# Kernel optimization log

Hardware: AMD Instinct MI355X
Metric: run time of the kernel (lower is better)

The kernel has to match this reference:

```python
import jax, jax.numpy as jnp
from jax import lax

D_MODEL = 1024
BATCH = 1
SEQ = 16384
DEPTH = 4

N_MIXERS = 4
N_MEM = 256
HEAD_DIM = 64
MEM_HEADS = 4
MEM_WIDTH = MEM_HEADS * HEAD_DIM
MLA_HEADS = 12
MLA_Q_LORA = 384
MLA_KV_LORA = 256
MLA_NOPE = 64
MLA_ROPE = 32
MLA_V = 64
ROPE_THETA = 10000.0
Q_BLOCK = 128
A_IN = MLA_Q_LORA + MLA_KV_LORA + MLA_ROPE + MEM_WIDTH
A_OUT = MLA_HEADS * MLA_V + MEM_WIDTH
DIL_GROUPS = ((128, 1), (512, 4), (2048, 16))
DIL_HEADS = 8
DIL_BLOCK = 64
DIL_QKV = len(DIL_GROUPS) * 3 * DIL_HEADS * HEAD_DIM
B_IN = DIL_QKV + MEM_WIDTH
B_OUT = DIL_HEADS * HEAD_DIM + MEM_WIDTH
ALIBI_MAX = 8.0
CONV_CH = 768
CONV_WIDTH = 31
C_IN = 2 * CONV_CH + MEM_WIDTH
C_OUT = CONV_CH + MEM_WIDTH
SC_CH = 768
SC_WIDTH = 3
D_IN = 3 * SC_CH + MEM_WIDTH
D_OUT = SC_CH + MEM_WIDTH
D_FF = 2816
EPS = 1e-6
NEG = -1e30


def _n_uses(m):
    return len(range(m, DEPTH, N_MIXERS))


def rms_norm(x, g):
    xf = x.astype(jnp.float32)
    y = xf * lax.rsqrt(jnp.mean(xf * xf, axis=-1, keepdims=True) + EPS)
    return (y * g.astype(jnp.float32)).astype(x.dtype)


def layer_norm(x, g, b):
    xf = x.astype(jnp.float32)
    mu = jnp.mean(xf, axis=-1, keepdims=True)
    var = jnp.mean(jnp.square(xf - mu), axis=-1, keepdims=True)
    y = (xf - mu) * lax.rsqrt(var + EPS)
    return (y * g.astype(jnp.float32) + b.astype(jnp.float32)).astype(x.dtype)


def swiglu(h, wg, wu, wd):
    return jnp.einsum('bsf,fd->bsd', jax.nn.silu(h @ wg) * (h @ wu), wd)


def depthwise_conv(u, w):
    width, ch = w.shape
    return lax.conv_general_dilated(
        u, w[:, None, :].astype(u.dtype), window_strides=(1,),
        padding=[(width // 2, width // 2)],
        dimension_numbers=('NWC', 'WIO', 'NWC'), feature_group_count=ch)


def alibi_slopes(n):
    return 2.0 ** (-ALIBI_MAX * (jnp.arange(n, dtype=jnp.float32) + 1.0) / n)


def apply_rope(t, cos, sin):
    if t.ndim == 4:
        cos, sin = cos[:, :, None, :], sin[:, :, None, :]
    half = t.shape[-1] // 2
    tf = t.astype(jnp.float32)
    t1, t2 = tf[..., :half], tf[..., half:]
    return jnp.concatenate([t1 * cos - t2 * sin, t1 * sin + t2 * cos], axis=-1).astype(t.dtype)


def memory_attention(q_mem, mem_n, w_kv):
    bsz, seq, _ = q_mem.shape
    kv = (mem_n @ w_kv).reshape(bsz, mem_n.shape[1], 2, MEM_HEADS, HEAD_DIM)
    k, v = kv[:, :, 0], kv[:, :, 1]
    q = q_mem.reshape(bsz, seq, MEM_HEADS, HEAD_DIM)
    s = jnp.einsum('bshd,bnhd->bhsn', q, k).astype(jnp.float32) * HEAD_DIM ** -0.5
    p = jax.nn.softmax(s, axis=-1).astype(v.dtype)
    return jnp.einsum('bhsn,bnhd->bshd', p, v).reshape(bsz, seq, MEM_WIDTH)


def mla_mixer(h, positions, w_in, q_g, kv_g, w_uq, w_ukv):
    bsz, seq, _ = h.shape
    z = h @ w_in
    o1 = MLA_Q_LORA
    o2 = o1 + MLA_KV_LORA
    o3 = o2 + MLA_ROPE
    c_q, c_kv, k_r, q_mem = z[..., :o1], z[..., o1:o2], z[..., o2:o3], z[..., o3:]
    half = MLA_ROPE // 2
    inv = ROPE_THETA ** (-jnp.arange(half, dtype=jnp.float32) / half)
    ang = positions.astype(jnp.float32)[..., None] * inv
    cos, sin = jnp.cos(ang), jnp.sin(ang)
    q = (rms_norm(c_q, q_g) @ w_uq).reshape(bsz, seq, MLA_HEADS, MLA_NOPE + MLA_ROPE)
    q_n, q_r = q[..., :MLA_NOPE], apply_rope(q[..., MLA_NOPE:], cos, sin)
    kv = (rms_norm(c_kv, kv_g) @ w_ukv).reshape(bsz, seq, MLA_HEADS, MLA_NOPE + MLA_V)
    k_n, v = kv[..., :MLA_NOPE], kv[..., MLA_NOPE:]
    k_r = apply_rope(k_r, cos, sin)
    scale = (MLA_NOPE + MLA_ROPE) ** -0.5
    nb = seq // Q_BLOCK
    qn_b = q_n.reshape(bsz, nb, Q_BLOCK, MLA_HEADS, MLA_NOPE).transpose(1, 0, 2, 3, 4)
    qr_b = q_r.reshape(bsz, nb, Q_BLOCK, MLA_HEADS, MLA_ROPE).transpose(1, 0, 2, 3, 4)

    def block(args):
        qn, qr = args
        s = (jnp.einsum('bqhd,bkhd->bhqk', qn, k_n)
             + jnp.einsum('bqhr,bkr->bhqk', qr, k_r)).astype(jnp.float32) * scale
        p = jax.nn.softmax(s, axis=-1).astype(v.dtype)
        return jnp.einsum('bhqk,bkhd->bqhd', p, v)

    o = lax.map(block, (qn_b, qr_b))
    o = o.transpose(1, 0, 2, 3, 4).reshape(bsz, seq, MLA_HEADS * MLA_V)
    return o, q_mem


def dilated_group(q, k, v, dilation, half, slopes):
    bsz, seq, nh, dh = q.shape
    sub_len = seq // dilation
    nb = -(-sub_len // DIL_BLOCK)
    lp = nb * DIL_BLOCK

    def sub(t):
        return t.reshape(bsz, sub_len, dilation, nh, dh).transpose(0, 2, 1, 3, 4)

    qs = jnp.pad(sub(q), ((0, 0), (0, 0), (0, lp - sub_len), (0, 0), (0, 0)))
    qs = qs.reshape(bsz, dilation, nb, DIL_BLOCK, nh, dh)

    def kv_blocks(t):
        t = jnp.pad(sub(t), ((0, 0), (0, 0), (DIL_BLOCK, lp - sub_len + DIL_BLOCK), (0, 0), (0, 0)))
        t = t.reshape(bsz, dilation, nb + 2, DIL_BLOCK, nh, dh)
        return jnp.concatenate([t[:, :, :-2], t[:, :, 1:-1], t[:, :, 2:]], axis=3)

    kb, vb = kv_blocks(k), kv_blocks(v)
    qi = jnp.arange(DIL_BLOCK)
    kj = jnp.arange(3 * DIL_BLOCK)
    rel = kj[None, :] - DIL_BLOCK - qi[:, None]
    key_idx = jnp.arange(nb)[:, None] * DIL_BLOCK - DIL_BLOCK + kj[None, :]
    mask = (jnp.abs(rel) <= half)[None] & ((key_idx >= 0) & (key_idx < sub_len))[:, None, :]
    dist = (jnp.abs(rel) * dilation).astype(jnp.float32)
    s = jnp.einsum('brnqhd,brnkhd->brnhqk', qs, kb).astype(jnp.float32) * dh ** -0.5
    s = s - slopes[:, None, None] * dist
    s = jnp.where(mask[:, None], s, NEG)
    lse = jax.nn.logsumexp(s, axis=-1)
    p = jnp.exp(s - lse[..., None]).astype(v.dtype)
    o = jnp.einsum('brnhqk,brnkhd->brnqhd', p, vb)
    o = o.reshape(bsz, dilation, lp, nh, dh)[:, :, :sub_len]
    o = o.transpose(0, 2, 1, 3, 4).reshape(bsz, seq, nh, dh)
    lse = lse.transpose(0, 1, 2, 4, 3).reshape(bsz, dilation, lp, nh)[:, :, :sub_len]
    lse = lse.transpose(0, 2, 1, 3).reshape(bsz, seq, nh)
    return o, lse


def dilated_mixer(h, w_in):
    bsz, seq, _ = h.shape
    z = h @ w_in
    n_g = len(DIL_GROUPS)
    zd = z[..., :DIL_QKV].reshape(bsz, seq, n_g, 3, DIL_HEADS, HEAD_DIM)
    q_mem = z[..., DIL_QKV:]
    slopes = alibi_slopes(n_g * DIL_HEADS).reshape(n_g, DIL_HEADS)
    outs, lses = [], []
    for g, (window, dilation) in enumerate(DIL_GROUPS):
        o, l = dilated_group(zd[:, :, g, 0], zd[:, :, g, 1], zd[:, :, g, 2],
                             dilation, window // (2 * dilation), slopes[g])
        outs.append(o)
        lses.append(l)
    wts = jax.nn.softmax(jnp.stack(lses, axis=0), axis=0)
    o = jnp.einsum('gbsh,gbshd->bshd', wts.astype(outs[0].dtype), jnp.stack(outs, axis=0))
    return o.reshape(bsz, seq, DIL_HEADS * HEAD_DIM), q_mem


def conformer_conv_mixer(h, w_in, conv_w, conv_b, ln_g, ln_b):
    z = h @ w_in
    a, gate, q_mem = z[..., :CONV_CH], z[..., CONV_CH:2 * CONV_CH], z[..., 2 * CONV_CH:]
    u = a * jax.nn.sigmoid(gate)
    u = depthwise_conv(u, conv_w) + conv_b
    u = jax.nn.silu(layer_norm(u, ln_g, ln_b))
    return u, q_mem


def short_conv_mixer(h, w_in, conv_w):
    z = h @ w_in
    bg, cg = z[..., :SC_CH], z[..., SC_CH:2 * SC_CH]
    hx, q_mem = z[..., 2 * SC_CH:3 * SC_CH], z[..., 3 * SC_CH:]
    return bg * depthwise_conv(cg * hx, conv_w), q_mem


def setup_inputs(seed: int = 0) -> dict:
    key = jax.random.key(seed)
    ks = jax.random.split(key, 32)
    f32 = jnp.float32

    def w(k, shape, fan_in):
        return jax.random.normal(k, shape, f32) * fan_in ** -0.5

    def gain(k, shape):
        return 1.0 + 0.05 * jax.random.normal(k, shape, f32)

    na, nb_, nc, nd = _n_uses(0), _n_uses(1), _n_uses(2), _n_uses(3)
    offset = jax.random.randint(ks[2], (BATCH, 1), 0, 4096, dtype=jnp.int32)
    positions = offset + jnp.arange(SEQ, dtype=jnp.int32)[None, :]
    return {
        "x": jax.random.normal(ks[0], (BATCH, SEQ, D_MODEL), f32),
        "mem": jax.random.normal(ks[1], (BATCH, N_MEM, D_MODEL), f32),
        "positions": positions,
        "norm_g": gain(ks[3], (DEPTH, 7, D_MODEL)),
        "ffn_w_gate": w(ks[4], (DEPTH, 2, D_MODEL, D_FF), D_MODEL),
        "ffn_w_up": w(ks[5], (DEPTH, 2, D_MODEL, D_FF), D_MODEL),
        "ffn_w_down": w(ks[6], (DEPTH, 2, D_FF, D_MODEL), D_FF),
        "mem_w_kv": w(ks[7], (DEPTH, D_MODEL, 2 * MEM_WIDTH), D_MODEL),
        "a_w_in": w(ks[8], (na, D_MODEL, A_IN), D_MODEL),
        "a_q_norm": gain(ks[9], (na, MLA_Q_LORA)),
        "a_kv_norm": gain(ks[10], (na, MLA_KV_LORA)),
        "a_w_uq": w(ks[11], (na, MLA_Q_LORA, MLA_HEADS * (MLA_NOPE + MLA_ROPE)), MLA_Q_LORA),
        "a_w_ukv": w(ks[12], (na, MLA_KV_LORA, MLA_HEADS * (MLA_NOPE + MLA_V)), MLA_KV_LORA),
        "a_w_out": w(ks[13], (na, A_OUT, D_MODEL), A_OUT),
        "b_w_in": w(ks[14], (nb_, D_MODEL, B_IN), D_MODEL),
        "b_w_out": w(ks[15], (nb_, B_OUT, D_MODEL), B_OUT),
        "c_w_in": w(ks[16], (nc, D_MODEL, C_IN), D_MODEL),
        "c_conv_w": w(ks[17], (nc, CONV_WIDTH, CONV_CH), CONV_WIDTH),
        "c_conv_b": 0.02 * jax.random.normal(ks[18], (nc, CONV_CH), f32),
        "c_ln_g": gain(ks[19], (nc, CONV_CH)),
        "c_ln_b": 0.02 * jax.random.normal(ks[20], (nc, CONV_CH), f32),
        "c_w_out": w(ks[21], (nc, C_OUT, D_MODEL), C_OUT),
        "d_w_in": w(ks[22], (nd, D_MODEL, D_IN), D_MODEL),
        "d_conv_w": w(ks[23], (nd, SC_WIDTH, SC_CH), SC_WIDTH),
        "d_w_out": w(ks[24], (nd, D_OUT, D_MODEL), D_OUT),
    }


def reference(x, mem, positions, norm_g, ffn_w_gate, ffn_w_up, ffn_w_down, mem_w_kv,
              a_w_in, a_q_norm, a_kv_norm, a_w_uq, a_w_ukv, a_w_out,
              b_w_in, b_w_out,
              c_w_in, c_conv_w, c_conv_b, c_ln_g, c_ln_b, c_w_out,
              d_w_in, d_conv_w, d_w_out):
    for i in range(DEPTH):
        g = norm_g[i]
        h = rms_norm(x, g[0])
        x = x + 0.5 * rms_norm(swiglu(h, ffn_w_gate[i, 0], ffn_w_up[i, 0], ffn_w_down[i, 0]), g[1])
        h = rms_norm(x, g[2])
        m, j = i % N_MIXERS, i // N_MIXERS
        if m == 0:
            o, q_mem = mla_mixer(h, positions, a_w_in[j], a_q_norm[j], a_kv_norm[j], a_w_uq[j], a_w_ukv[j])
            w_out = a_w_out[j]
        elif m == 1:
            o, q_mem = dilated_mixer(h, b_w_in[j])
            w_out = b_w_out[j]
        elif m == 2:
            o, q_mem = conformer_conv_mixer(h, c_w_in[j], c_conv_w[j], c_conv_b[j], c_ln_g[j], c_ln_b[j])
            w_out = c_w_out[j]
        else:
            o, q_mem = short_conv_mixer(h, d_w_in[j], d_conv_w[j])
            w_out = d_w_out[j]
        mo = memory_attention(q_mem, rms_norm(mem, g[6]), mem_w_kv[i])
# ... rest of the reference not shown
```

## Files before the change

### kernel.hip

```cpp
#include <hip/hip_runtime.h>
#include <hip/hip_cooperative_groups.h>
#include <cstdio>
#include <cstdint>
namespace cg = cooperative_groups;

#ifndef MK_MULTI_LAUNCH
#define MK_MULTI_LAUNCH 0
#endif

#define LAS __attribute__((address_space(3)))
typedef unsigned short bf16_t;
typedef short bf16x8 __attribute__((ext_vector_type(8)));
typedef short s16x4 __attribute__((ext_vector_type(4)));
typedef float f32x2 __attribute__((ext_vector_type(2)));
typedef float f32x4 __attribute__((ext_vector_type(4)));
typedef float f32x16 __attribute__((ext_vector_type(16)));
typedef unsigned u32x2 __attribute__((ext_vector_type(2)));
typedef unsigned u32x4 __attribute__((ext_vector_type(4)));
typedef __bf16 bf2_t __attribute__((ext_vector_type(2)));
#define DI __device__ __forceinline__

constexpr int S = 16384, DM = 1024, FF = 2816;
constexpr float EPS = 1e-6f;
constexpr float LOG2E = 1.4426950408889634f;
constexpr int NWAVES = 8, NTHREADS = 512;
constexpr int LDS_BYTES = 147456;

constexpr size_t MiB = 1ull << 20;
constexpr size_t WS_CS = 0;
constexpr size_t WS_RINVQ = 2 * MiB;
constexpr size_t WS_RINVK = 2 * MiB + 65536;
constexpr size_t WS_MEMK = 2 * MiB + 131072;
constexpr size_t WS_MEMVT = 2 * MiB + 262144;
constexpr size_t WS_MEMN = 2 * MiB + 524288;
constexpr size_t WS_KR = 3 * MiB;
constexpr size_t WS_LSE = 4 * MiB;
constexpr size_t WS_WGU = 6 * MiB;
constexpr size_t WS_WD = 28 * MiB;
constexpr size_t WS_WIN = 39 * MiB;
constexpr size_t WS_WOUT = 49 * MiB;
constexpr size_t WS_WUQ = 51 * MiB;
constexpr size_t WS_WUKV = 52 * MiB;
constexpr size_t WS_WMKV = 53 * MiB;
constexpr size_t WS_HB = 54 * MiB;
constexpr size_t WS_CAT = 86 * MiB;
constexpr size_t WS_AUX = 118 * MiB;
constexpr size_t WS_Z = 166 * MiB;
constexpr size_t WS_END = 318 * MiB;
constexpr size_t ZO_Y = 88 * MiB, ZO_Q = 32 * MiB, ZO_KN = 72 * MiB, ZO_VT = 96 * MiB;

enum { K_P0 = 0, K_PREP, K_MEMKV, K_GU, K_DOWN, K_ROW, K_INPROJ, K_MLASTAT, K_MEMATT, K_UPQ, K_UPK, K_UPV, K_MLAATT, K_DILATT, K_MERGE, K_CONV, K_SCONV, K_OUTPROJ };
struct OpTable { unsigned v[96]; int n; };
constexpr OpTable make_ops() {
    OpTable t{}; int n = 0;
    auto add = [&](int k, int L, int f, int sync) { t.v[n++] = (unsigned)k | ((unsigned)L << 8) | ((unsigned)f << 16) | ((unsigned)sync << 24); };
    add(K_P0, 0, 0, 0); add(K_PREP, 0, 0, 1);
    for (int L = 0; L < 4; ++L) {
        add(K_MEMKV, L, 0, 0); add(K_GU, L, 0, 1); add(K_DOWN, L, 0, 1); add(K_ROW, L, 0, 1);
        add(K_INPROJ, L, 0, 1);
        if (L == 0) { add(K_MLASTAT, L, 0, 0); add(K_MEMATT, L, 0, 1); add(K_UPQ, L, 0, 0); add(K_UPK, L, 0, 0); add(K_UPV, L, 0, 1); add(K_MLAATT, L, 0, 1); }
        if (L == 1) { add(K_DILATT, L, 0, 0); add(K_MEMATT, L, 0, 1); add(K_MERGE, L, 0, 1); }
        if (L == 2) { add(K_CONV, L, 0, 0); add(K_MEMATT, L, 0, 1); }
        if (L == 3) { add(K_SCONV, L, 0, 0); add(K_MEMATT, L, 0, 1); }
        add(K_OUTPROJ, L, 0, 1); add(K_ROW, L, 1, 1);
        add(K_GU, L, 1, 1); add(K_DOWN, L, 1, 1);
        if (L < 3) { add(K_ROW, L, 2, 0); add(K_PREP, L + 1, 0, 1); } else add(K_ROW, L, 2, 1);
    }
    t.n = n; return t;
}
constexpr OpTable H_OPS = make_ops();
__constant__ OpTable D_OPS = make_ops();

__constant__ float INVF[16] = {1.000000000e+00f, 5.623413324e-01f, 3.162277639e-01f, 1.778279394e-01f, 1.000000015e-01f, 5.623413250e-02f, 3.162277490e-02f, 1.778279431e-02f,
                               9.999999776e-03f, 5.623413250e-03f, 3.162277630e-03f, 1.778279431e-03f, 1.000000047e-03f, 5.623413017e-04f, 3.162277571e-04f, 1.778279402e-04f};

DI unsigned pk2(float lo, float hi) { f32x2 v = {lo, hi}; bf2_t r = __builtin_convertvector(v, bf2_t); return __builtin_bit_cast(unsigned, r); }
DI float bf2f(unsigned short b) { return __uint_as_float(((unsigned)b) << 16); }
DI float bflo(unsigned w) { return __uint_as_float(w << 16); }
DI float bfhi(unsigned w) { return __uint_as_float(w & 0xffff0000u); }
DI float wave_sum(float v) {
#pragma unroll
    for (int o = 1; o < 64; o <<= 1) v += __shfl_xor(v, o);
    return v;
}
DI float fexp2(float x) { return __builtin_amdgcn_exp2f(x); }
DI float frcp(float x) { return __builtin_amdgcn_rcpf(x); }
DI float silu_f(float g) { return g * frcp(1.f + fexp2(-g * LOG2E)); }
DI float sigmoid_f(float g) { return frcp(1.f + fexp2(-g * LOG2E)); }

namespace pg8 {
constexpr int BM = 256, BK = 64, HALF = 128, HTB = HALF * BK * 2, STAGE_BYTES = 8 * HTB, NXCD = 8, WGM = 8;
DI int lds_byte(int r, int c) { const int st = (r >> 4) * 2 + (c >> 5), rr = r & 15, cc = c & 31, ob = rr * 64 + cc * 2; return st * 1024 + (ob ^ (((ob >> 9) & 1) << 5)); }
DI void stage_rc(int b, int& R, int& C) { const int st = b / 1024, sb = b % 1024, swz = sb ^ (((sb >> 9) & 1) << 5); R = (st >> 1) * 16 + swz / 64; C = (st & 1) * 32 + (swz % 64) / 2; }
DI int perm32(int rho) { const int n = rho >> 4, i = rho & 15; return 8 * (i >> 2) + 4 * n + (i & 3); }

struct Unit { int pm, pn; };
struct Gemm { const bf16_t* A; const bf16_t* Bt; int M, N, K, lda, ldb; };

struct StaticOrder {
    int nM, nN, nwg, G, c;
    DI void init(int M, int N, int G_, int c_) { nM = M / BM; nN = N / BM; nwg = nM * nN; G = G_; c = c_; }
    DI bool next(int i, Unit& u) const {
        const long L = (long)i * G + c; if (L >= nwg) return false;
        int wgid = (int)L; { const int q = nwg / NXCD, r = nwg % NXCD, xcd = wgid % NXCD, off = wgid / NXCD; wgid = (xcd < r ? xcd * (q + 1) : r * (q + 1) + (xcd - r) * q) + off; }
        const int nig = WGM * nN, gid = wgid / nig, fm = gid * WGM, gsz = (nM - fm) < WGM ? (nM - fm) : WGM;
        u.pm = fm + ((wgid % nig) % gsz); u.pn = (wgid % nig) / gsz; return true;
    }
};


struct EpiF32 {
    static constexpr bool PERM = false;
    float* O; int ldc;
    DI void operator()(const f32x4 (&acc)[2][2][4][2], const Unit& u, int wr, int wc, int fr, int fq) const {
        const int row0 = u.pm * BM + wr * 64 + fr, col0 = u.pn * BM + wc * 32 + 4 * fq;
#pragma unroll
        for (int ai = 0; ai < 2; ++ai)
#pragma unroll
            for (int m = 0; m < 4; ++m) { float* rowp = O + (size_t)(row0 + ai * HALF + m * 16) * ldc + col0;
// ... 202 lines not shown
            for (int b = 0; b < 2; ++b)
#pragma unroll
                for (int m = 0; m < 4; ++m)
#pragma unroll
                    for (int n = 0; n < 2; ++n) acc[a][b][m][n] = (f32x4){0.f, 0.f, 0.f, 0.f};
        cur = nxt; cA = nA; cB = nB; ++ui;
        if (wr == 1) PG8_BAR;
    }
    PG8_WAIT_V(0);
    PG8_BAR;
#undef PG8_SA
#undef PG8_SB
#undef PG8_STAGE
#undef PG8_LDA
#undef PG8_LDB
#undef PG8_MMA
#undef PG8_WAIT_V
#undef PG8_WAIT_L
#undef PG8_BAR
#undef PG8_SCHED
}
}

#define MFMA32(a, b, c) __builtin_amdgcn_mfma_f32_32x32x16_bf16((a), (b), (c), 0, 0, 0)
template <int KS, class SF>
DI void attn_tile(const LAS unsigned char* Kt, const int kstr, const LAS unsigned char* Vt, const int vstr,
                  const bf16x8 (&qf)[KS], f32x16 (&o)[2], float& m, float& l, const int l32, const int hl, SF sf) {
    f32x16 st[2];
#pragma unroll
    for (int kb = 0; kb < 2; ++kb) {
        f32x16 a;
#pragma unroll
        for (int i = 0; i < 16; ++i) a[i] = 0.f;
        const LAS unsigned char* kp = Kt + (32 * kb + l32) * kstr + 16 * hl;
#pragma unroll
        for (int s = 0; s < KS; ++s) a = MFMA32(*(const LAS bf16x8*)(kp + 32 * s), qf[s], a);
        st[kb] = a;
    }
    float mx = -INFINITY;
#pragma unroll
    for (int kb = 0; kb < 2; ++kb)
#pragma unroll
        for (int j = 0; j < 16; ++j) { const float v = sf(st[kb][j], 32 * kb + (j & 3) + 8 * (j >> 2) + 4 * hl); st[kb][j] = v; mx = fmaxf(mx, v); }
    mx = fmaxf(mx, __shfl_xor(mx, 32));
    const float mn = fmaxf(m, mx);
    const float ms = (mn == -INFINITY) ? 0.f : mn;
    const float alpha = fexp2(m - ms);
    float ps = 0.f;
#pragma unroll
    for (int kb = 0; kb < 2; ++kb)
#pragma unroll
        for (int j = 0; j < 16; ++j) { const float p = fexp2(st[kb][j] - ms); st[kb][j] = p; ps += p; }
    ps += __shfl_xor(ps, 32);
    l = l * alpha + ps; m = mn;
#pragma unroll
    for (int db = 0; db < 2; ++db)
#pragma unroll
        for (int i = 0; i < 16; ++i) o[db][i] *= alpha;
#pragma unroll
    for (int kb = 0; kb < 2; ++kb)
#pragma unroll
        for (int s2 = 0; s2 < 2; ++s2) {
            u32x4 pw;
            pw.x = pk2(st[kb][8 * s2 + 0], st[kb][8 * s2 + 1]); pw.y = pk2(st[kb][8 * s2 + 2], st[kb][8 * s2 + 3]);
            pw.z = pk2(st[kb][8 * s2 + 4], st[kb][8 * s2 + 5]); pw.w = pk2(st[kb][8 * s2 + 6], st[kb][8 * s2 + 7]);
            const bf16x8 pb = __builtin_bit_cast(bf16x8, pw);
#pragma unroll
            for (int db = 0; db < 2; ++db) {
                const LAS unsigned char* vp = Vt + (32 * db + l32) * vstr + (32 * kb + 16 * s2 + 4 * hl) * 2;
                const s16x4 lo = *(const LAS s16x4*)vp, hi = *(const LAS s16x4*)(vp + 16);
                const bf16x8 va = __builtin_shufflevector(lo, hi, 0, 1, 2, 3, 4, 5, 6, 7);
                o[db] = MFMA32(va, pb, o[db]);
            }
        }
}
DI void attn_store(bf16_t* orow, const f32x16 (&o)[2], const float inv, const int hl) {
#pragma unroll
    for (int db = 0; db < 2; ++db)
#pragma unroll
        for (int gq = 0; gq < 4; ++gq) { u32x2 w; w.x = pk2(o[db][4 * gq] * inv, o[db][4 * gq + 1] * inv); w.y = pk2(o[db][4 * gq + 2] * inv, o[db][4 * gq + 3] * inv);
            *(u32x2*)(orow + 32 * db + 8 * gq + 4 * hl) = w; }
}

struct Args { const void* in[25]; float* out; unsigned char* ws; int lo, hi; };

DI void row_op(const float* xin, float* xout, const float* Y, const float* gA, const float sc, const float* gB, bf16_t* hb, const int lane) {
    f32x4 v[4];
#pragma unroll
    for (int j = 0; j < 4; ++j) v[j] = ((const f32x4*)xin)[lane + 64 * j];
    if (Y) {
        f32x4 y[4]; float ss = 0.f;
#pragma unroll
        for (int j = 0; j < 4; ++j) { y[j] = ((const f32x4*)Y)[lane + 64 * j]; ss += (y[j][0] * y[j][0] + y[j][1] * y[j][1]) + (y[j][2] * y[j][2] + y[j][3] * y[j][3]); }
        ss = wave_sum(ss);
        const float ri = sc / sqrtf(ss * (1.f / 1024.f) + EPS);
#pragma unroll
        for (int j = 0; j < 4; ++j) { const f32x4 gv = ((const f32x4*)gA)[lane + 64 * j]; v[j] += y[j] * gv * ri; }
    }
    if (xout) {
#pragma unroll
        for (int j = 0; j < 4; ++j) ((f32x4*)xout)[lane + 64 * j] = v[j];
    }
    if (gB) {
        float ss = 0.f;
#pragma unroll
        for (int j = 0; j < 4; ++j) ss += (v[j][0] * v[j][0] + v[j][1] * v[j][1]) + (v[j][2] * v[j][2] + v[j][3] * v[j][3]);
        ss = wave_sum(ss);
        const float ri = 1.f / sqrtf(ss * (1.f / 1024.f) + EPS);
#pragma unroll
        for (int j = 0; j < 4; ++j) { const f32x4 gv = ((const f32x4*)gB)[lane + 64 * j]; const f32x4 ov = v[j] * gv * ri;
            u32x2 w; w.x = pk2(ov[0], ov[1]); w.y = pk2(ov[2], ov[3]); ((u32x2*)hb)[lane + 64 * j] = w; }
    }
}

DI int map_row(const int kind, const int nr) {
    if (kind == 0) return nr;
    if (kind == 1) return 256 * (nr >> 7) + (nr & 127);
    const int h = nr >> 7, w = nr & 127; return (w < 64) ? 64 * h + w : 768 + 64 * h + (w - 64);
}
DI void xpose_seg(const float* W, const int ldw, const int K, const int col0, const int ncols, bf16_t* WT, const int ldt, const int drow0, const int kind,
                  const float* gain, LAS float* scr, int& base, const int gw, const int NGW, const int lane) {
    const int nblk = ncols >> 5, nitems = (K >> 6) * nblk;
    int start = (gw - (base % NGW) + NGW) % NGW;
    for (int it = start; it < nitems; it += NGW) {
        const int kb = it / nblk, nb = it - kb * nblk, k0 = 64 * kb, n0 = 32 * nb;
#pragma unroll 8
        for (int i = 0; i < 32; ++i) { const int kk = 2 * i + (lane >> 5); float w = W[(size_t)(k0 + kk) * ldw + col0 + n0 + (lane & 31)]; if (gain) w *= gain[k0 + kk]; scr[kk * 33 + (lane & 31)] = w; }
        asm volatile("s_waitcnt lgkmcnt(0)" ::: "memory");
        const int c = lane & 7;
#pragma unroll
        for (int j = 0; j < 4; ++j) { const int n = (lane >> 3) + 8 * j; const LAS float* s = scr + (8 * c) * 33 + n;
            u32x4 o; o.x = pk2(s[0 * 33], s[1 * 33]); o.y = pk2(s[2 * 33], s[3 * 33]); o.z = pk2(s[4 * 33], s[5 * 33]); o.w = pk2(s[6 * 33], s[7 * 33]);
            *(u32x4*)(WT + (size_t)(drow0 + map_row(kind, n0 + n)) * ldt + k0 + 8 * c) = o; }
        asm volatile("s_waitcnt lgkmcnt(0)" ::: "memory");
    }
    base += nitems;
}

__global__ void __launch_bounds__(NTHREADS, 2) fwd_megakernel(Args args) {
    extern __shared__ __attribute__((aligned(16))) unsigned char lds_raw[];
    LAS unsigned char* lds = (LAS unsigned char*)lds_raw;
    cg::grid_group grid = cg::this_grid();
    const int G = gridDim.x;
    const int wave_s = __builtin_amdgcn_readfirstlane((int)(threadIdx.x >> 6));
#define xres (args.out)
#define in_x ((const float*)args.in[0])
#define in_mem ((const float*)args.in[1])
#define in_pos ((const int*)args.in[2])
#define norm_g ((const float*)args.in[3])
#define CS ((f32x2*)(ws + WS_CS))
#define RINVQ ((float*)(ws + WS_RINVQ))
#define RINVK ((float*)(ws + WS_RINVK))
#define MEMK ((bf16_t*)(ws + WS_MEMK))
#define MEMVT ((bf16_t*)(ws + WS_MEMVT))
#define MEMN ((bf16_t*)(ws + WS_MEMN))
#define KR ((bf16_t*)(ws + WS_KR))
#define LSE ((float*)(ws + WS_LSE))
#define WGU ((bf16_t*)(ws + WS_WGU))
#define WD ((bf16_t*)(ws + WS_WD))
#define WIN ((bf16_t*)(ws + WS_WIN))
#define WOUT ((bf16_t*)(ws + WS_WOUT))
#define WUQ ((bf16_t*)(ws + WS_WUQ))
#define WUKV ((bf16_t*)(ws + WS_WUKV))
#define WMKV ((bf16_t*)(ws + WS_WMKV))
#define HB ((bf16_t*)(ws + WS_HB))
#define CAT ((bf16_t*)(ws + WS_CAT))
#define OG ((bf16_t*)(ws + WS_AUX))
#define Z ((bf16_t*)(ws + WS_Z))
#define Y ((float*)(ws + WS_Z + ZO_Y))
#define QB ((bf16_t*)(ws + WS_Z + ZO_Q))
#define KN ((bf16_t*)(ws + WS_Z + ZO_KN))
#define VT ((bf16_t*)(ws + WS_Z + ZO_VT))

    for (int opi = args.lo; opi < args.hi; ++opi) {
        int lane; asm volatile("v_mbcnt_lo_u32_b32 %0, -1, 0\n\tv_mbcnt_hi_u32_b32 %0, -1, %0" : "=v"(lane));
        int bx = blockIdx.x; asm volatile("" : "+s"(bx));
        unsigned char* ws = args.ws; asm volatile("" : "+s"(ws));
        const int wave = wave_s, tid = wave * 64 + lane;
        const int gw = bx * NWAVES + wave, NGW = G * NWAVES;
#define l32 (lane & 31)
#define hl (lane >> 5)
        const unsigned op = D_OPS.v[opi];
        const int kind = op & 255, L = (op >> 8) & 255, f = (op >> 16) & 255, dosync = (op >> 24) & 1;
        switch (kind) {
        case K_P0: {
            for (int r = gw; r < S; r += NGW) row_op(in_x + (size_t)r * DM, xres + (size_t)r * DM, nullptr, nullptr, 0.f, norm_g, HB + (size_t)r * DM, lane);
            for (int idx = bx * NTHREADS + tid; idx < S * 16; idx += G * NTHREADS) {
                const int t = idx >> 4, i = idx & 15;
                const float ang = (float)in_pos[t] * INVF[i];
                const float kf = rintf(ang * 0.15915494309189535f);
                const float rr = (float)((double)ang - (double)kf * 6.283185307179586);
                CS[idx] = (f32x2){cosf(rr), sinf(rr)};
            }
        } break;
        case K_PREP: {
            for (int r = gw; r < 256; r += NGW) row_op(in_mem + (size_t)r * DM, nullptr, nullptr, nullptr, 0.f, norm_g + (size_t)(L * 7 + 6) * DM, MEMN + (size_t)r * DM, lane);
            LAS float* scr = (LAS float*)(lds + wave * 16384);
            int base = 0;
            for (int ff = 0; ff < 2; ++ff) {
                const float* wg = (const float*)args.in[4] + (size_t)(L * 2 + ff) * DM * FF;
                const float* wu = (const float*)args.in[5] + (size_t)(L * 2 + ff) * DM * FF;
                const float* wd = (const float*)args.in[6] + (size_t)(L * 2 + ff) * FF * DM;
                xpose_seg(wg, FF, DM, 0, FF, WGU + (size_t)ff * 5632 * DM, DM, 0, 1, nullptr, scr, base, gw, NGW, lane);
                xpose_seg(wu, FF, DM, 0, FF, WGU + (size_t)ff * 5632 * DM, DM, 128, 1, nullptr, scr, base, gw, NGW, lane);
                xpose_seg(wd, DM, FF, 0, DM, WD + (size_t)ff * DM * FF, FF, 0, 0, nullptr, scr, base, gw, NGW, lane);
            }
            xpose_seg((const float*)args.in[7] + (size_t)L * DM * 512, 512, DM, 0, 512, WMKV, DM, 0, 0, nullptr, scr, base, gw, NGW, lane);
            if (L == 0) {
                xpose_seg((const float*)args.in[8], 928, DM, 0, 928, WIN, DM, 0, 0, nullptr, scr, base, gw, NGW, lane);
                xpose_seg((const float*)args.in[11], 1152, 384, 0, 1152, WUQ, 384, 0, 0, (const float*)args.in[9], scr, base, gw, NGW, lane);
                xpose_seg((const float*)args.in[12], 1536, 256, 0, 1536, WUKV, 256, 0, 2, (const float*)args.in[10], scr, base, gw, NGW, lane);
                xpose_seg((const float*)args.in[13], DM, DM, 0, DM, WOUT, DM, 0, 0, nullptr, scr, base, gw, NGW, lane);
                for (int idx = bx * NTHREADS + tid; idx < (96 * 1024 + 128 * 384) / 8; idx += G * NTHREADS) {
                    unsigned z0 = 0u; asm volatile("" : "+v"(z0));
                    const u32x4 zz = {z0, z0, z0, z0};
                    if (idx < 96 * 1024 / 8) *(u32x4*)(WIN + (size_t)928 * DM + (size_t)idx * 8) = zz;
                    else *(u32x4*)(WUQ + (size_t)1152 * 384 + (size_t)(idx - 96 * 1024 / 8) * 8) = zz;
                }
            } else if (L == 1) {
                xpose_seg((const float*)args.in[14], 4864, DM, 0, 4864, WIN, DM, 0, 0, nullptr, scr, base, gw, NGW, lane);
                xpose_seg((const float*)args.in[15], DM, 768, 0, DM, WOUT, 768, 0, 0, nullptr, scr, base, gw, NGW, lane);
            } else if (L == 2) {
                const float* w = (const float*)args.in[16];
                xpose_seg(w, 1792, DM, 0, 768, WIN, DM, 0, 1, nullptr, scr, base, gw, NGW, lane);
                xpose_seg(w, 1792, DM, 768, 768, WIN, DM, 128, 1, nullptr, scr, base, gw, NGW, lane);
                xpose_seg(w, 1792, DM, 1536, 256, WIN, DM, 1536, 0, nullptr, scr, base, gw, NGW, lane);
                xpose_seg((const float*)args.in[21], DM, DM, 0, DM, WOUT, DM, 0, 0, nullptr, scr, base, gw, NGW, lane);
// ... 224 lines not shown
                    if (t >= 0 && t < S) v = *(const u32x4*)(Z + (size_t)t * 1024 + 8 * c);
                    *(LAS u32x4*)(lds + rr * RSTR + 16 * c) = v;
                }
                __syncthreads();
                int cgx = tid & 255; asm volatile("" : "+v"(cgx));
                const int th = wave >> 2;
                float v[3][8], s1[8], s2[8];
#pragma unroll
                for (int k = 0; k < 3; ++k) {
                    const int c = cgx + 256 * k;
                    float wj[31];
                    const float* cwp = cw + c; asm volatile("" : "+v"(cwp));
#pragma unroll
                    for (int j = 0; j < 31; ++j) wj[j] = cwp[j * 768];
                    const float bias = cb[c];
                    float acc[8];
#pragma unroll
                    for (int o = 0; o < 8; ++o) acc[o] = bias;
#pragma unroll
                    for (int i = 0; i < 38; ++i) {
                        const float xv = bf2f(*(const LAS bf16_t*)(lds + (th * 8 + i) * RSTR + 2 * c));
#pragma unroll
                        for (int o = 0; o < 8; ++o) { if (i - o >= 0 && i - o < 31) acc[o] += wj[i - o] * xv; }
                        if ((i & 7) == 7) asm volatile("" ::: "memory");
                    }
#pragma unroll
                    for (int o = 0; o < 8; ++o) v[k][o] = acc[o];
                    asm volatile("" ::: "memory");
                }
#pragma unroll
                for (int o = 0; o < 8; ++o) { s1[o] = (v[0][o] + v[1][o]) + v[2][o]; s2[o] = (v[0][o] * v[0][o] + v[1][o] * v[1][o]) + v[2][o] * v[2][o]; }
#pragma unroll
                for (int o = 0; o < 8; ++o) { s1[o] = wave_sum(s1[o]); s2[o] = wave_sum(s2[o]); }
                if (lane == 0) {
#pragma unroll
                    for (int o = 0; o < 8; ++o) { red[wave * 16 + o] = s1[o]; red[wave * 16 + 8 + o] = s2[o]; }
                }
                __syncthreads();
#pragma unroll
                for (int o = 0; o < 8; ++o) {
                    const float a = (red[(th * 4 + 0) * 16 + o] + red[(th * 4 + 1) * 16 + o]) + (red[(th * 4 + 2) * 16 + o] + red[(th * 4 + 3) * 16 + o]);
                    const float q = (red[(th * 4 + 0) * 16 + 8 + o] + red[(th * 4 + 1) * 16 + 8 + o]) + (red[(th * 4 + 2) * 16 + 8 + o] + red[(th * 4 + 3) * 16 + 8 + o]);
                    const float mean = a * (1.f / 768.f);
                    const float var = fmaxf(q * (1.f / 768.f) - mean * mean, 0.f);
                    s1[o] = mean; s2[o] = 1.f / sqrtf(var + EPS);
                }
#pragma unroll
                for (int k = 0; k < 3; ++k) {
                    const int c = cgx + 256 * k;
                    const float gg = lng[c], bb = lnb[c];
#pragma unroll
                    for (int o = 0; o < 8; ++o) {
                        const float yv = (v[k][o] - s1[o]) * s2[o] * gg + bb;
                        CAT[(size_t)(t0 + th * 8 + o) * 1024 + c] = (bf16_t)(pk2(silu_f(yv), 0.f) & 0xffffu);
                    }
                }
                __syncthreads();
            }
        } break;
        case K_SCONV: {
            const float* dw = (const float*)args.in[23];
            for (int idx = bx * NTHREADS + tid; idx < S * 96; idx += G * NTHREADS) {
                const int t = idx / 96, c = idx - t * 96;
                const bf16_t* zr = Z + (size_t)t * 1792;
                const u32x4 bg = *(const u32x4*)(zr + 8 * c);
                const u32x4 v0 = *(const u32x4*)(zr + 768 + 8 * c);
                u32x4 vm = {0u, 0u, 0u, 0u}, vp = {0u, 0u, 0u, 0u};
                if (t > 0) vm = *(const u32x4*)(zr - 1792 + 768 + 8 * c);
                if (t < S - 1) vp = *(const u32x4*)(zr + 1792 + 768 + 8 * c);
                const f32x4 wa0 = *(const f32x4*)(dw + 8 * c), wa1 = *(const f32x4*)(dw + 8 * c + 4);
                const f32x4 wb0 = *(const f32x4*)(dw + 768 + 8 * c), wb1 = *(const f32x4*)(dw + 768 + 8 * c + 4);
                const f32x4 wc0 = *(const f32x4*)(dw + 1536 + 8 * c), wc1 = *(const f32x4*)(dw + 1536 + 8 * c + 4);
                u32x4 w;
                w.x = pk2(bflo(bg.x) * (wa0[0] * bflo(vm.x) + wb0[0] * bflo(v0.x) + wc0[0] * bflo(vp.x)), bfhi(bg.x) * (wa0[1] * bfhi(vm.x) + wb0[1] * bfhi(v0.x) + wc0[1] * bfhi(vp.x)));
                w.y = pk2(bflo(bg.y) * (wa0[2] * bflo(vm.y) + wb0[2] * bflo(v0.y) + wc0[2] * bflo(vp.y)), bfhi(bg.y) * (wa0[3] * bfhi(vm.y) + wb0[3] * bfhi(v0.y) + wc0[3] * bfhi(vp.y)));
                w.z = pk2(bflo(bg.z) * (wa1[0] * bflo(vm.z) + wb1[0] * bflo(v0.z) + wc1[0] * bflo(vp.z)), bfhi(bg.z) * (wa1[1] * bfhi(vm.z) + wb1[1] * bfhi(v0.z) + wc1[1] * bfhi(vp.z)));
                w.w = pk2(bflo(bg.w) * (wa1[2] * bflo(vm.w) + wb1[2] * bflo(v0.w) + wc1[2] * bflo(vp.w)), bfhi(bg.w) * (wa1[3] * bfhi(vm.w) + wb1[3] * bfhi(v0.w) + wc1[3] * bfhi(vp.w)));
                *(u32x4*)(CAT + (size_t)t * 1024 + 8 * c) = w;
            }
        } break;
        default: break;
        }
        __syncthreads();
        if (dosync && opi + 1 < args.hi) grid.sync();
    }
}

extern "C" void kernel_launch(void* const* d_in, const int* in_sizes, int n_in, void* d_out, int out_size, void* d_ws, size_t ws_size, hipStream_t stream) {
    static int grid = 0;
    if (grid == 0) {
        if (n_in != 25 || out_size != S * DM || ws_size < WS_END) { fprintf(stderr, "kernel_launch: unexpected shapes (n_in %d, out %d, ws %zu < %zu)\n", n_in, out_size, ws_size, (size_t)WS_END); grid = -1; return; }
        int dev = 0, cus = 0, per_cu = 0;
        if (hipGetDevice(&dev) != hipSuccess || hipDeviceGetAttribute(&cus, hipDeviceAttributeMultiprocessorCount, dev) != hipSuccess) { grid = -1; return; }
        if (hipFuncSetAttribute((const void*)fwd_megakernel, hipFuncAttributeMaxDynamicSharedMemorySize, LDS_BYTES) != hipSuccess) { fprintf(stderr, "kernel_launch: hipFuncSetAttribute failed\n"); grid = -1; return; }
        if (hipOccupancyMaxActiveBlocksPerMultiprocessor(&per_cu, (const void*)fwd_megakernel, NTHREADS, LDS_BYTES) != hipSuccess || per_cu < 1) { fprintf(stderr, "kernel_launch: occupancy query says %d\n", per_cu); per_cu = 1; }
        (void)hipGetLastError();
        grid = cus * per_cu;
    }
    if (grid < 0) return;
    Args a{};
    for (int i = 0; i < 25; ++i) a.in[i] = d_in[i];
    a.out = (float*)d_out; a.ws = (unsigned char*)d_ws;
#if MK_MULTI_LAUNCH
    int lo = 0;
    for (int i = 0; i < H_OPS.n; ++i) {
        if ((H_OPS.v[i] >> 24) & 1u) { a.lo = lo; a.hi = i + 1; hipLaunchKernelGGL(fwd_megakernel, dim3(grid), dim3(NTHREADS), LDS_BYTES, stream, a); lo = i + 1; }
    }
#else
    a.lo = 0; a.hi = H_OPS.n;
    void* kargs[] = {&a};
    hipError_t e = hipLaunchCooperativeKernel((const void*)fwd_megakernel, dim3(grid), dim3(NTHREADS), kargs, LDS_BYTES, stream);
    if (e != hipSuccess) fprintf(stderr, "cooperative launch failed: %s (grid %d)\n", hipGetErrorString(e), grid);
#endif
}
```

Before: 6.155 ms.

## Replace cooperative grid.sync with hierarchical per-XCD atomic barrier

Replaces every grid-wide sync after the first with a custom two-level barrier. Blocks first gather on a counter for their XCD, and one arriver per XCD then joins a top-level counter. Generation words are used for release, and a spin timeout acts as a safety escape. The first seam still uses grid.sync so that the per-XCD block counts are registered before use. The aim is to cut contention and latency of the cooperative-groups barrier across the many syncs in the megakernel. In exchange it adds a memset per launch and relies on correct hand-written memory fences.

```diff
diff --git a/kernel.hip b/kernel.hip
--- a/kernel.hip
+++ b/kernel.hip
@@ -35,6 +35,7 @@
 constexpr size_t WS_MEMN = 2 * MiB + 524288;
 constexpr size_t WS_KR = 3 * MiB;
 constexpr size_t WS_LSE = 4 * MiB;
+constexpr size_t WS_BAR = 5 * MiB + 512 * 1024;
 constexpr size_t WS_WGU = 6 * MiB;
 constexpr size_t WS_WD = 28 * MiB;
 constexpr size_t WS_WIN = 39 * MiB;
@@ -403,6 +404,62 @@
             *(u32x2*)(orow + 32 * db + 8 * gq + 4 * hl) = w; }
 }
 
+#define XB_TMO      128
+#define XB_XCNT(j)  (256  + 64 * (j))
+#define XB_XSUB(j)  (1280 + 64 * (j))
+#define XB_XGEN(j)  (2304 + 64 * (j))
+#define XB_TOP      3328
+#define XB_TOPGEN   3392
+#define XCD_BAR_WORDS 3456
+#define XB_SPIN_CAP (1u << 18)
+DI unsigned xb_ld(unsigned* p)              { return __hip_atomic_load(p, __ATOMIC_RELAXED, __HIP_MEMORY_SCOPE_AGENT); }
+DI unsigned xb_add(unsigned* p, unsigned v) { return __hip_atomic_fetch_add(p, v, __ATOMIC_RELAXED, __HIP_MEMORY_SCOPE_AGENT); }
+DI unsigned xb_xcc_id() { return (unsigned)__builtin_amdgcn_s_getreg((3 << 11) | 20) & 0xFu; }
+#define XB_SPIN(cond, bar) do { unsigned _sp = 0; while (cond) { __builtin_amdgcn_s_sleep(1); \
+    if ((++_sp & 255u) == 0u) { if (xb_ld(&(bar)[XB_TMO])) break; if (_sp > XB_SPIN_CAP) { atomicAdd(&(bar)[XB_TMO], 1u); break; } } } } while (0)
+struct XcdBarrier { unsigned* bar; unsigned x; volatile LAS unsigned* st; };
+DI void xcd_barrier_complete(unsigned* bar, unsigned x, unsigned& nloc, unsigned& nx) {
+    const unsigned G = gridDim.x * gridDim.y * gridDim.z;
+    unsigned sum, cnt, mine, sp = 0u;
+    for (;;) {
+        sum = 0u; cnt = 0u; mine = 0u;
+#pragma unroll
+        for (unsigned j = 0; j < 16; ++j) { const unsigned c = xb_ld(&bar[XB_XCNT(j)]); sum += c; cnt += (c > 0u) ? 1u : 0u; mine = (j == x) ? c : mine; }
+        if (sum == G) break;
+        __builtin_amdgcn_s_sleep(1);
+        if ((++sp & 255u) == 0u) { if (xb_ld(&bar[XB_TMO])) break; if (sp > XB_SPIN_CAP) { atomicAdd(&bar[XB_TMO], 1u); break; } }
+    }
+    nloc = mine > 0u ? mine : 1u; nx = cnt > 0u ? cnt : 1u;
+}
+DI void xcd_barrier(const XcdBarrier& b, const int tid) {
+    asm volatile("s_waitcnt vmcnt(0)" ::: "memory");
+    __syncthreads();
+    if (tid == 0) {
+        unsigned* bar = b.bar;
+        __builtin_amdgcn_s_waitcnt(0);
+        unsigned nloc = b.st[0], nx = b.st[1];
+        if (nloc == 0u) { xcd_barrier_complete(bar, b.x, nloc, nx); b.st[0] = nloc; b.st[1] = nx; }
+        const unsigned old = xb_add(&bar[XB_XSUB(b.x)], 1u);
+        const unsigned gen = old / nloc;
+        if (old + 1u == (gen + 1u) * nloc) {
+            __builtin_amdgcn_fence(__ATOMIC_RELEASE, "agent");
+            asm volatile("s_waitcnt vmcnt(0)" ::: "memory");
+            const unsigned og = xb_add(&bar[XB_TOP], 1u);
+            const unsigned tg = og / nx;
+            if (og + 1u == (tg + 1u) * nx) xb_add(&bar[XB_TOPGEN], 1u);
+            else XB_SPIN(xb_ld(&bar[XB_TOPGEN]) == tg, bar);
+            __builtin_amdgcn_fence(__ATOMIC_ACQUIRE, "agent");
+            xb_add(&bar[XB_XGEN(b.x)], 1u);
+            asm volatile("s_waitcnt vmcnt(0)" ::: "memory");
+        } else {
+            XB_SPIN(xb_ld(&bar[XB_XGEN(b.x)]) == gen, bar);
+            __builtin_amdgcn_fence(__ATOMIC_ACQUIRE, "agent");
+            asm volatile("s_waitcnt vmcnt(0)" ::: "memory");
+        }
+    }
+    __syncthreads();
+}
+
 struct Args { const void* in[25]; float* out; unsigned char* ws; int lo, hi; };
 
 DI void row_op(const float* xin, float* xout, const float* Y, const float* gA, const float sc, const float* gB, bf16_t* hb, const int lane) {
@@ -464,6 +521,12 @@
     cg::grid_group grid = cg::this_grid();
     const int G = gridDim.x;
     const int wave_s = __builtin_amdgcn_readfirstlane((int)(threadIdx.x >> 6));
+    volatile LAS unsigned* xst = (volatile LAS unsigned*)(lds + (LDS_BYTES - 16));
+    if (threadIdx.x < 4) xst[threadIdx.x] = 0u;
+    __syncthreads();
+    XcdBarrier xbar; xbar.bar = (unsigned*)(args.ws + WS_BAR); xbar.x = xb_xcc_id(); xbar.st = xst;
+    if (threadIdx.x == 0 && args.hi - args.lo > 1) (void)xb_add(&xbar.bar[XB_XCNT(xbar.x)], 1u);
+    bool first_seam = true;
 #define xres (args.out)
 #define in_x ((const float*)args.in[0])
 #define in_mem ((const float*)args.in[1])
@@ -854,7 +917,10 @@
         default: break;
         }
         __syncthreads();
-        if (dosync && opi + 1 < args.hi) grid.sync();
+        if (dosync && opi + 1 < args.hi) {
+            if (first_seam) { grid.sync(); first_seam = false; }
+            else xcd_barrier(xbar, tid);
+        }
     }
 }
 
@@ -870,6 +936,7 @@
         grid = cus * per_cu;
     }
     if (grid < 0) return;
+    if (hipMemsetAsync((unsigned char*)d_ws + WS_BAR, 0, 16384, stream) != hipSuccess) { fprintf(stderr, "kernel_launch: memset of the barrier words failed\n"); return; }
     Args a{};
     for (int i = 0; i < 25; ++i) a.in[i] = d_in[i];
     a.out = (float*)d_out; a.ws = (unsigned char*)d_ws;
```

After: 5.369 ms. 1.15x faster.
